# Kernel tuning notes

Hardware: AMD Instinct MI355X
Metric: run time of the kernel (lower is better)

Reference implementation:

```python
import jax, jax.numpy as jnp
from jax import lax

D_MODEL = 1024
BATCH = 8
SEQ = 4096
DEPTH = 2
DEC_BATCH = 16
DEC_SEQ = 32
PAST_LEN = 1024

EXPAND = 2
MIX_WIDTH = EXPAND * D_MODEL
N_A_LAYERS = DEPTH // 2
N_B_LAYERS = DEPTH - N_A_LAYERS
RWKV_HEAD = 64
RWKV_HEADS = MIX_WIDTH // RWKV_HEAD
DECAY_RANK = 64
ICLR_RANK = 64
SB_HEAD = 128
SB_HEADS = MIX_WIDTH // SB_HEAD
BLOCK_Q = 128
RMS_EPS = 1e-6
GN_EPS = 64e-5
L2_EPS = 1e-12


def rms_norm(x, g):
    xf = x.astype(jnp.float32)
    y = xf * lax.rsqrt(jnp.mean(xf * xf, axis=-1, keepdims=True) + RMS_EPS)
    return y.astype(x.dtype) * g


def ada_modulate(x, c, g, w_ada, b_ada):
    shift, scale, gate = jnp.split(c @ w_ada + b_ada, 3, axis=-1)
    h = rms_norm(x, g) * (1 + scale[:, None]) + shift[:, None]
    return h, gate[:, None]


def l2_normalize(x):
    xf = x.astype(jnp.float32)
    return (xf * lax.rsqrt(jnp.sum(xf * xf, axis=-1, keepdims=True) + L2_EPS)).astype(x.dtype)


def rwkv7_recurrence(r, decay, k, v, kk, a, s0):
    def step(s, inp):
        r_t, w_t, k_t, v_t, kk_t, a_t = inp
        s_kk = jnp.einsum('bhvk,bhk->bhv', s, kk_t)
        s = (s * w_t[:, :, None, :]
             - s_kk[..., None] * (kk_t * a_t)[:, :, None, :]
             + v_t[..., None] * k_t[:, :, None, :])
        return s, jnp.einsum('bhvk,bhk->bhv', s, r_t)
    xs = tuple(jnp.swapaxes(t.astype(jnp.float32), 0, 1) for t in (r, decay, k, v, kk, a))
    s_fin, ys = lax.scan(step, s0.astype(jnp.float32), xs)
    return jnp.swapaxes(ys, 0, 1).astype(v.dtype), s_fin.astype(s0.dtype)


def rwkv7_layer(x, c, shift_prev, s0, norm_g, ada_w, ada_b, w_in, mu_in, mu_w, mu_a,
                w0, w1, w2, a0, a1, a2, k_k, k_a, r_k, ln_g, ln_b, w_out):
    B, T, _ = x.shape
    h, gate = ada_modulate(x, c, norm_g, ada_w, ada_b)
    h_prev = jnp.concatenate([shift_prev[:, None].astype(h.dtype), h[:, :-1]], axis=1)
    dx = h_prev - h
    w_mu = (w_in.reshape(D_MODEL, 4, MIX_WIDTH) * mu_in.T[:, :, None]).reshape(D_MODEL, 4 * MIX_WIDTH)
    proj = jnp.concatenate([h, dx], axis=-1) @ jnp.concatenate([w_in, w_mu], axis=0)
    r, k, v, z = jnp.split(proj, 4, axis=-1)
    xw = h + dx * mu_w
    xa = h + dx * mu_a
    w_log = -jax.nn.softplus(-(w0 + jnp.tanh(xw @ w1) @ w2)) - 0.5
    decay = jnp.exp(-jnp.exp(w_log.astype(jnp.float32)))
    a = jax.nn.sigmoid(a0 + (xa @ a1) @ a2)
    heads = lambda t: t.reshape(B, T, RWKV_HEADS, RWKV_HEAD)
    r, k, v, a, decay = heads(r), heads(k), heads(v), heads(a), heads(decay)
    kk = l2_normalize(k * k_k.reshape(RWKV_HEADS, RWKV_HEAD))
    k = k * (1 + (a - 1) * k_a.reshape(RWKV_HEADS, RWKV_HEAD))
    y, s_new = rwkv7_recurrence(r, decay, k, v, kk, a, s0)
    yf = y.astype(jnp.float32)
    mean = jnp.mean(yf, axis=-1, keepdims=True)
    var = jnp.mean(jnp.square(yf - mean), axis=-1, keepdims=True)
    y = ((yf - mean) * lax.rsqrt(var + GN_EPS)).astype(y.dtype)
    y = y * ln_g.reshape(RWKV_HEADS, RWKV_HEAD) + ln_b.reshape(RWKV_HEADS, RWKV_HEAD)
    y = y + jnp.sum(r * k * r_k, axis=-1, keepdims=True) * v
    y = y.reshape(B, T, MIX_WIDTH) * jax.nn.silu(z)
    return x + gate * (y @ w_out), h[:, -1], s_new


def head_rms(x, g):
    xf = x.astype(jnp.float32)
    y = xf * lax.rsqrt(jnp.mean(xf * xf, axis=-1, keepdims=True) + RMS_EPS)
    return y.astype(x.dtype) * g


def shared_kv(x_mid, kv_norm_g, kv_w, k_gain):
    B, T, _ = x_mid.shape
    k, v = jnp.split(rms_norm(x_mid, kv_norm_g) @ kv_w, 2, axis=-1)
    k = head_rms(k.reshape(B, T, SB_HEADS, SB_HEAD), k_gain)
    return k, v.reshape(B, T, SB_HEADS, SB_HEAD)


def sb_block(q, k, v, q_start):
    Tq, Tk = q.shape[1], k.shape[1]
    z = jnp.einsum('bqhd,bkhd->bhqk', q, k).astype(jnp.float32) * (SB_HEAD ** -0.5)
    q_pos = q_start + jnp.arange(Tq)
    k_pos = jnp.arange(Tk)
    mask = k_pos[None, :] < q_pos[:, None]
    log_stay = jnp.where(mask, jax.nn.log_sigmoid(-z), 0.0)
    tail = lax.cumsum(log_stay, axis=3, reverse=True) - log_stay
    weights = jnp.where(mask, jnp.exp(jax.nn.log_sigmoid(z) + tail), 0.0)
    return jnp.einsum('bhqk,bkhd->bqhd', weights.astype(v.dtype), v)


def sb_sweep(q, k, v, offset):
    T = q.shape[1]
    outs = []
    for s in range(0, T, BLOCK_Q):
        e = min(s + BLOCK_Q, T)
        outs.append(sb_block(q[:, s:e], k[:, :offset + e], v[:, :offset + e], offset + s))
    return jnp.concatenate(outs, axis=1)


def sb_layer(x, c, k_all, v_all, offset, norm_g, ada_w, ada_b, w_in, q_gain, w_out):
    B, T, _ = x.shape
    h, gate = ada_modulate(x, c, norm_g, ada_w, ada_b)
    q, z = jnp.split(h @ w_in, 2, axis=-1)
    q = head_rms(q.reshape(B, T, SB_HEADS, SB_HEAD), q_gain)
    o = sb_sweep(q, k_all, v_all, offset).reshape(B, T, MIX_WIDTH)
    return x + gate * ((o * jax.nn.silu(z)) @ w_out)


def trunk(x, c, past_k, past_v, shift0, wkv0, p):
    new_shift, new_wkv = [], []
    k_new = v_new = k_all = v_all = None
    offset = 0 if past_k is None else past_k.shape[1]
    for layer in range(DEPTH):
        if layer < N_A_LAYERS:
            i = layer
            x, sh, s = rwkv7_layer(
                x, c, shift0[i], wkv0[i], p['a_norm_g'][i], p['a_ada_w'][i], p['a_ada_b'][i],
                p['a_w_in'][i], p['a_mu_in'][i], p['a_mu_w'][i], p['a_mu_a'][i],
                p['a_w0'][i], p['a_w1'][i], p['a_w2'][i], p['a_a0'][i], p['a_a1'][i], p['a_a2'][i],
                p['a_k_k'][i], p['a_k_a'][i], p['a_r_k'][i], p['a_ln_g'][i], p['a_ln_b'][i],
                p['a_w_out'][i])
            new_shift.append(sh)
            new_wkv.append(s)
            if layer == N_A_LAYERS - 1:
                k_new, v_new = shared_kv(x, p['kv_norm_g'], p['kv_w'], p['k_gain'])
                if past_k is None:
                    k_all, v_all = k_new, v_new
                else:
                    k_all = jnp.concatenate([past_k.astype(k_new.dtype), k_new], axis=1)
                    v_all = jnp.concatenate([past_v.astype(v_new.dtype), v_new], axis=1)
        else:
            j = layer - N_A_LAYERS
            x = sb_layer(x, c, k_all, v_all, offset, p['b_norm_g'][j], p['b_ada_w'][j],
                         p['b_ada_b'][j], p['b_w_in'][j], p['b_q_gain'][j], p['b_w_out'][j])
    return x, k_new, v_new, jnp.stack(new_wkv), jnp.stack(new_shift)


def setup_inputs(seed: int = 0) -> dict:
    key = jax.random.key(seed)
    ks = iter(jax.random.split(key, 48))
    f32 = jnp.float32
    nrm = lambda shape, s: jax.random.normal(next(ks), shape, f32) * s
    uni = lambda shape: jax.random.uniform(next(ks), shape, f32)
    D, E, NA, NB = D_MODEL, MIX_WIDTH, N_A_LAYERS, N_B_LAYERS
    return {
        'x_prompt': nrm((BATCH, SEQ, D), 1.0),
        'x_sample': nrm((DEC_BATCH, DEC_SEQ, D), 1.0),
        'cache_k': nrm((DEC_BATCH, PAST_LEN, SB_HEADS, SB_HEAD), 1.0),
        'cache_v': nrm((DEC_BATCH, PAST_LEN, SB_HEADS, SB_HEAD), 1.0),
        'state_wkv': nrm((NA, DEC_BATCH, RWKV_HEADS, RWKV_HEAD, RWKV_HEAD), RWKV_HEAD ** -0.5),
        'state_shift': nrm((NA, DEC_BATCH, D), 1.0),
        'c_prompt': nrm((BATCH, D), 1.0),
        'c_sample': nrm((DEC_BATCH, D), 1.0),
        'a_norm_g': 1.0 + nrm((NA, D), 0.05),
        'a_ada_w': nrm((NA, D, 3 * D), 0.5 * D ** -0.5),
        'a_ada_b': nrm((NA, 3 * D), 0.01),
        'a_w_in': nrm((NA, D, 4 * E), D ** -0.5),
        'a_mu_in': uni((NA, 4, D)),
        'a_mu_w': uni((NA, D)),
        'a_mu_a': uni((NA, D)),
        'a_w0': nrm((NA, E), 0.5),
        'a_w1': nrm((NA, D, DECAY_RANK), D ** -0.5),
        'a_w2': nrm((NA, DECAY_RANK, E), 0.5 * DECAY_RANK ** -0.5),
        'a_a0': nrm((NA, E), 0.5),
        'a_a1': nrm((NA, D, ICLR_RANK), D ** -0.5),
        'a_a2': nrm((NA, ICLR_RANK, E), 0.5 * ICLR_RANK ** -0.5),
        'a_k_k': 0.85 + nrm((NA, E), 0.05),
        'a_k_a': 1.0 + nrm((NA, E), 0.05),
        'a_r_k': nrm((NA, RWKV_HEADS, RWKV_HEAD), 0.1),
        'a_ln_g': 1.0 + nrm((NA, E), 0.05),
        'a_ln_b': nrm((NA, E), 0.01),
        'a_w_out': nrm((NA, E, D), E ** -0.5),
        'kv_norm_g': 1.0 + nrm((D,), 0.05),
        'kv_w': nrm((D, 2 * E), D ** -0.5),
        'k_gain': 1.0 + nrm((SB_HEAD,), 0.05),
        'b_norm_g': 1.0 + nrm((NB, D), 0.05),
        'b_ada_w': nrm((NB, D, 3 * D), 0.5 * D ** -0.5),
        'b_ada_b': nrm((NB, 3 * D), 0.01),
        'b_w_in': nrm((NB, D, 2 * E), D ** -0.5),
        'b_q_gain': 1.0 + nrm((NB, SB_HEAD), 0.05),
        'b_w_out': nrm((NB, E, D), E ** -0.5),
    }


def reference(x_prompt, x_sample, cache_k, cache_v, state_wkv, state_shift, c_prompt, c_sample,
              a_norm_g, a_ada_w, a_ada_b, a_w_in, a_mu_in, a_mu_w, a_mu_a, a_w0, a_w1, a_w2,
              a_a0, a_a1, a_a2, a_k_k, a_k_a, a_r_k, a_ln_g, a_ln_b, a_w_out,
              kv_norm_g, kv_w, k_gain,
              b_norm_g, b_ada_w, b_ada_b, b_w_in, b_q_gain, b_w_out):
    p = dict(a_norm_g=a_norm_g, a_ada_w=a_ada_w, a_ada_b=a_ada_b, a_w_in=a_w_in, a_mu_in=a_mu_in,
             a_mu_w=a_mu_w, a_mu_a=a_mu_a, a_w0=a_w0, a_w1=a_w1, a_w2=a_w2, a_a0=a_a0,
             a_a1=a_a1, a_a2=a_a2, a_k_k=a_k_k, a_k_a=a_k_a, a_r_k=a_r_k, a_ln_g=a_ln_g,
             a_ln_b=a_ln_b, a_w_out=a_w_out, kv_norm_g=kv_norm_g, kv_w=kv_w, k_gain=k_gain,
             b_norm_g=b_norm_g, b_ada_w=b_ada_w, b_ada_b=b_ada_b, b_w_in=b_w_in,
             b_q_gain=b_q_gain, b_w_out=b_w_out)
    bp = x_prompt.shape[0]
    shift0_p = jnp.zeros((N_A_LAYERS, bp, D_MODEL), x_prompt.dtype)
    wkv0_p = jnp.zeros((N_A_LAYERS, bp, RWKV_HEADS, RWKV_HEAD, RWKV_HEAD), x_prompt.dtype)
    y_prompt, k_prompt, v_prompt, wkv_prompt, shift_prompt = trunk(
        x_prompt, c_prompt, None, None, shift0_p, wkv0_p, p)
    y_sample, k_sample, v_sample, wkv_sample, shift_sample = trunk(
        x_sample, c_sample, cache_k, cache_v, state_shift, state_wkv, p)
    return (y_prompt, y_sample, k_prompt, v_prompt, wkv_prompt, shift_prompt,
            k_sample, v_sample, wkv_sample, shift_sample)
```

## Files before the change

kernel.hip:

```cpp
#include <hip/hip_runtime.h>
#include <hip/hip_cooperative_groups.h>
#include <cstdio>
namespace cg = cooperative_groups;

typedef unsigned short u16;
typedef short bf16x8 __attribute__((ext_vector_type(8)));
typedef short s16x4 __attribute__((ext_vector_type(4)));
typedef float f32x4 __attribute__((ext_vector_type(4)));
typedef float f32x2 __attribute__((ext_vector_type(2)));
typedef __bf16 bf16x2_t __attribute__((ext_vector_type(2)));
typedef _Float16 h2_t __attribute__((ext_vector_type(2)));

#define DEV __device__ __forceinline__

#define NTOK 33280
#define TP 32768
#define NTHREADS 512

#define OFF_Y_P 0
#define OFF_Y_S 33554432
#define OFF_K_P 34078720
#define OFF_V_P 101187584
#define OFF_WKV_P 168296448
#define OFF_SH_P 169345024
#define OFF_K_S 169353216
#define OFF_V_S 170401792
#define OFF_WKV_S 171450368
#define OFF_SH_S 173547520

#define SLOT 136314880ull
#define WS_W (7ull * SLOT)
#define WS_WT_IN (WS_W)
#define WS_WT_OUTA (WS_WT_IN + 16777216ull)
#define WS_WT_KV (WS_WT_OUTA + 4194304ull)
#define WS_WT_INB (WS_WT_KV + 8388608ull)
#define WS_WT_OUTB (WS_WT_INB + 8388608ull)
#define WS_W2T (WS_WT_OUTB + 4194304ull)
#define WS_A2T (WS_W2T + 262144ull)
#define WS_L1T (WS_A2T + 262144ull)
#define WS_MOD (WS_L1T + 524288ull)
#define WS_SH (WS_MOD + 589824ull)
#define WS_CTR (WS_SH + 49152ull)
#define WS_BAR (WS_CTR + 4096ull)
#define WS_END (WS_BAR + 256ull)
#define WS_H0 (6ull * SLOT)
#define WS_T (6ull * SLOT + 68157440ull)

struct Params {
  const float* in[36];
  float* out;
  char* ws;
};

enum { I_XP = 0, I_XS, I_CK, I_CV, I_SWKV, I_SSH, I_CP, I_CS, I_ANG, I_AADAW, I_AADAB, I_AWIN, I_AMUIN, I_AMUW, I_AMUA,
       I_AW0, I_AW1, I_AW2, I_AA0, I_AA1, I_AA2, I_AKK, I_AKA, I_ARK, I_ALNG, I_ALNB, I_AWOUT, I_KVNG, I_KVW, I_KGAIN,
       I_BNG, I_BADAW, I_BADAB, I_BWIN, I_BQG, I_BWOUT };

DEV int seq_of(int t) { return t < TP ? (t >> 12) : 8 + ((t - TP) >> 5); }
DEV bool seq_start(int t) { return t < TP ? ((t & 4095) == 0) : (((t - TP) & 31) == 0); }

DEV unsigned pack2(float a, float b) {
  f32x2 v = {a, b};
  bf16x2_t r = __builtin_convertvector(v, bf16x2_t);
  return *(unsigned*)&r;
}
DEV unsigned packh2(float a, float b) {
  f32x2 v = {a, b};
  h2_t r = __builtin_convertvector(v, h2_t);
  return *(unsigned*)&r;
}
DEV float bflo(unsigned w) { return __uint_as_float(w << 16); }
DEV float bfhi(unsigned w) { return __uint_as_float(w & 0xffff0000u); }
DEV void unpack8(const uint4& x, float* f) {
  f[0] = bflo(x.x); f[1] = bfhi(x.x); f[2] = bflo(x.y); f[3] = bfhi(x.y);
  f[4] = bflo(x.z); f[5] = bfhi(x.z); f[6] = bflo(x.w); f[7] = bfhi(x.w);
}
DEV float sigmoidf_(float x) { return 1.0f / (1.0f + __expf(-x)); }

template <int CTRL>
DEV float dppf(float x) {
  return __int_as_float(__builtin_amdgcn_update_dpp(0, __float_as_int(x), CTRL, 0xf, 0xf, true));
}
DEV float red4(float x) { x += dppf<0xB1>(x); x += dppf<0x4E>(x); return x; }
DEV float red8(float x) { x = red4(x); x += dppf<0x141>(x); return x; }
DEV float red16(float x) { x = red8(x); x += dppf<0x140>(x); return x; }
DEV float wave_sum(float x) {
#pragma unroll
  for (int o = 32; o >= 1; o >>= 1) x += __shfl_xor(x, o);
  return x;
}


#define SCHED_SLOT_OFF 147440
DEV int xcc_id() { return (int)(__builtin_amdgcn_s_getreg((3 << 11) | 20) & 0x7u); }
DEV unsigned* sched_ctr(const Params& p, int phase_slot, int list) { return (unsigned*)(p.ws + WS_CTR) + (phase_slot * 8 + list) * 16; }
DEV int sched_first(unsigned* ctr, char* smem) {
  int* slot = (int*)(smem + SCHED_SLOT_OFF);
  __syncthreads();
  if (threadIdx.x == 0) *slot = (int)atomicAdd(ctr, 1u);
  __syncthreads();
  return *slot;
}

DEV void group_sync(unsigned* bar, unsigned target) {
  __syncthreads();
  if (threadIdx.x == 0) {
    __hip_atomic_fetch_add(bar, 1u, __ATOMIC_RELAXED, __HIP_MEMORY_SCOPE_AGENT);
    while (__hip_atomic_load(bar, __ATOMIC_RELAXED, __HIP_MEMORY_SCOPE_AGENT) < target) __builtin_amdgcn_s_sleep(2);
  }
  __syncthreads();
}
DEV int sched_prefetch(unsigned* ctr) { return threadIdx.x == 0 ? (int)atomicAdd(ctr, 1u) : 0; }
DEV int sched_commit(int nxt, char* smem) {
  int* slot = (int*)(smem + SCHED_SLOT_OFF);
  __syncthreads();
  if (threadIdx.x == 0) *slot = nxt;
  __syncthreads();
  return *slot;
}

#define GEMM_STAGE_BYTES 49152

template <int AMODE>
DEV void gemm_main(f32x4 (&acc)[4][4], const u16* __restrict__ A, int lda, const u16* __restrict__ Bt, int ldb, int nk,
                   int m0, int n0, const float* __restrict__ mu, const u16* __restrict__ SH, char* smem) {
  const int tid = threadIdx.x, lane = tid & 63, wid = tid >> 6, wr = wid >> 1, wc = wid & 1, fr = lane & 15, fq = lane >> 4;
  const int lrow = tid >> 3, lch = tid & 7;
#pragma unroll
  for (int i = 0; i < 4; ++i)
#pragma unroll
    for (int j = 0; j < 4; ++j) acc[i][j] = (f32x4){0.f, 0.f, 0.f, 0.f};

  const u16* pa0; const u16* pa1; const u16* pa2; const u16* pa3;
  const u16* pp0 = nullptr;
  const int arow = 4 * lrow;
  {
    int m = m0 + arow;
    pa0 = A + (size_t)m * lda + lch * 8;
    pa1 = pa0 + lda; pa2 = pa1 + lda; pa3 = pa2 + lda;
    if (AMODE != 0) pp0 = seq_start(m) ? SH + seq_of(m) * 1024 + lch * 8 : pa0 - lda;
  }
  const u16* pb0 = Bt + (size_t)(n0 + lrow) * ldb + lch * 8;
  const u16* pb1 = pb0 + (size_t)64 * ldb;
  const int woffB = lrow * 128 + ((lch ^ ((lrow >> 1) & 7)) << 4);
  const int woffA0 = (arow + 0) * 128 + ((lch ^ (((arow + 0) >> 1) & 7)) << 4);
  const int woffA1 = (arow + 1) * 128 + ((lch ^ (((arow + 1) >> 1) & 7)) << 4);
  const int woffA2 = (arow + 2) * 128 + ((lch ^ (((arow + 2) >> 1) & 7)) << 4);
  const int woffA3 = (arow + 3) * 128 + ((lch ^ (((arow + 3) >> 1) & 7)) << 4);

  uint4 ra0, ra1, ra2, ra3, rp0, rb0, rb1;
  float4 mu0, mu1;
  rp0 = make_uint4(0, 0, 0, 0);
  mu0 = mu1 = make_float4(0, 0, 0, 0);

#define G_LOAD(kt)                                                                     \
  {                                                                                    \
    const int k0_ = (kt) * 64;                                                         \
    if (AMODE == 0) {                                                                  \
      ra0 = *(const uint4*)(pa0 + k0_); ra1 = *(const uint4*)(pa1 + k0_);              \
      ra2 = *(const uint4*)(pa2 + k0_); ra3 = *(const uint4*)(pa3 + k0_);              \
    } else if (AMODE == 1) {                                                           \
      ra0 = *(const uint4*)(pa0 + k0_); ra1 = *(const uint4*)(pa1 + k0_);              \
      ra2 = *(const uint4*)(pa2 + k0_); ra3 = *(const uint4*)(pa3 + k0_);              \
      rp0 = *(const uint4*)(pp0 + k0_);                                                \
      mu0 = *(const float4*)(mu + k0_ + lch * 8); mu1 = *(const float4*)(mu + k0_ + lch * 8 + 4); \
    } else {                                                                           \
      const int kk_ = k0_ & 1023;                                                      \
      ra0 = *(const uint4*)(pa0 + kk_); ra1 = *(const uint4*)(pa1 + kk_);              \
      ra2 = *(const uint4*)(pa2 + kk_); ra3 = *(const uint4*)(pa3 + kk_);              \
      if (k0_ >= 1024) rp0 = *(const uint4*)(pp0 + kk_);                               \
    }                                                                                  \
    rb0 = *(const uint4*)(pb0 + k0_); rb1 = *(const uint4*)(pb1 + k0_);                \
  }

#define G_XFORM(dst, a_, p_, kt)                                                       \
  {                                                                                    \
    if (AMODE == 0) dst = a_;                                                          \
    else if (AMODE == 1) {                                                             \
      float h_[8], q_[8]; unpack8(a_, h_); unpack8(p_, q_);                            \
      dst.x = pack2(h_[0] + mu0.x * (q_[0] - h_[0]), h_[1] + mu0.y * (q_[1] - h_[1])); \
      dst.y = pack2(h_[2] + mu0.z * (q_[2] - h_[2]), h_[3] + mu0.w * (q_[3] - h_[3])); \
      dst.z = pack2(h_[4] + mu1.x * (q_[4] - h_[4]), h_[5] + mu1.y * (q_[5] - h_[5])); \
      dst.w = pack2(h_[6] + mu1.z * (q_[6] - h_[6]), h_[7] + mu1.w * (q_[7] - h_[7])); \
    } else {                                                                           \
      if ((kt) * 64 >= 1024) {                                                         \
        float h_[8], q_[8]; unpack8(a_, h_); unpack8(p_, q_);                          \
        dst.x = pack2(q_[0] - h_[0], q_[1] - h_[1]); dst.y = pack2(q_[2] - h_[2], q_[3] - h_[3]); \
        dst.z = pack2(q_[4] - h_[4], q_[5] - h_[5]); dst.w = pack2(q_[6] - h_[6], q_[7] - h_[7]); \
      } else dst = a_;                                                                 \
    }                                                                                  \
  }

#define G_STORE(stage, kt)                                                             \
  {                                                                                    \
    char* sA_ = smem + (stage) * GEMM_STAGE_BYTES; char* sB_ = sA_ + 32768;            \
    uint4 v_;                                                                          \
    G_XFORM(v_, ra0, rp0, kt); *(uint4*)(sA_ + woffA0) = v_;                           \
    G_XFORM(v_, ra1, ra0, kt); *(uint4*)(sA_ + woffA1) = v_;                           \
    G_XFORM(v_, ra2, ra1, kt); *(uint4*)(sA_ + woffA2) = v_;                           \
// ... 206 lines not shown
    tile[kl * 65 + n4 + 0] = v.x * s; tile[kl * 65 + n4 + 1] = v.y * s;
    tile[kl * 65 + n4 + 2] = v.z * s; tile[kl * 65 + n4 + 3] = v.w * s;
  }
  __syncthreads();
  {
    int nl = tid >> 3, k8 = (tid & 7) * 8;
    uint4 o;
    o.x = pack2(tile[(k8 + 0) * 65 + nl], tile[(k8 + 1) * 65 + nl]);
    o.y = pack2(tile[(k8 + 2) * 65 + nl], tile[(k8 + 3) * 65 + nl]);
    o.z = pack2(tile[(k8 + 4) * 65 + nl], tile[(k8 + 5) * 65 + nl]);
    o.w = pack2(tile[(k8 + 6) * 65 + nl], tile[(k8 + 7) * 65 + nl]);
    *(uint4*)(dst + (size_t)(drow0 + n0 + nl) * dstride + dcol0 + k0 + k8) = o;
  }
  __syncthreads();
}

DEV void phase_prep(const Params& p, char* smem) {
  const int tid = threadIdx.x;
  char* ws = p.ws;
  if (blockIdx.x < 96) {
    float* cL = (float*)smem;
    float* red = (float*)(smem + 98304);
    for (int e = tid; e < 24 * 256; e += NTHREADS) {
      int s = e >> 8, k4 = (e & 255) * 4;
      float4 v = s < 8 ? *(const float4*)(p.in[I_CP] + s * 1024 + k4) : *(const float4*)(p.in[I_CS] + (s - 8) * 1024 + k4);
      *(float4*)(cL + s * 1024 + k4) = v;
    }
    __syncthreads();
    for (int item = blockIdx.x; item < 96; item += gridDim.x) {
      const int l = item / 48, j0 = (item % 48) * 64;
      const float* W = (l == 0 ? p.in[I_AADAW] : p.in[I_BADAW]);
      const float* bias = (l == 0 ? p.in[I_AADAB] : p.in[I_BADAB]);
      const int col = tid & 63, kg = tid >> 6;
      float acc[24];
#pragma unroll
      for (int s = 0; s < 24; ++s) acc[s] = 0.f;
      for (int k = kg * 128; k < kg * 128 + 128; ++k) {
        float w = W[(size_t)k * 3072 + j0 + col];
#pragma unroll
        for (int s = 0; s < 24; ++s) acc[s] += cL[s * 1024 + k] * w;
      }
#pragma unroll
      for (int s = 0; s < 24; ++s) red[(kg * 24 + s) * 64 + col] = acc[s];
      __syncthreads();
      float* mod = (float*)(ws + WS_MOD);
      for (int e = tid; e < 24 * 64; e += NTHREADS) {
        int s = e >> 6, c = e & 63;
        float t = bias[j0 + c];
#pragma unroll
        for (int g = 0; g < 8; ++g) t += red[(g * 24 + s) * 64 + c];
        mod[(size_t)(l * 24 + s) * 3072 + j0 + c] = t;
      }
      __syncthreads();
    }
  }
  if (blockIdx.x == 0) for (int e = tid; e < 1024; e += NTHREADS) ((unsigned*)(ws + WS_CTR))[e] = 0u;
  if (blockIdx.x == gridDim.x - 1) {
    u16* SH = (u16*)(ws + WS_SH);
    for (int e = tid; e < 24 * 1024; e += NTHREADS) {
      int s = e >> 10, k = e & 1023;
      float v = s < 8 ? 0.f : p.in[I_SSH][(s - 8) * 1024 + k];
      SH[e] = (u16)(pack2(v, 0.f) & 0xffff);
    }
  }
  const int NT_TOTAL = 2048 + 512 + 1024 + 1024 + 512 + 32 + 32 + 64;
  for (int t = blockIdx.x; t < NT_TOTAL; t += gridDim.x) {
    const float* src; int K, N; u16* dst; int dstride, drow0 = 0, dcol0 = 0; const float* scale = nullptr; int tt = t;
    if (tt < 2048) { src = p.in[I_AWIN]; K = 1024; N = 8192; dst = (u16*)(ws + WS_WT_IN); dstride = 1024; }
    else if ((tt -= 2048) < 512) { src = p.in[I_AWOUT]; K = 2048; N = 1024; dst = (u16*)(ws + WS_WT_OUTA); dstride = 2048; }
    else if ((tt -= 512) < 1024) { src = p.in[I_KVW]; K = 1024; N = 4096; dst = (u16*)(ws + WS_WT_KV); dstride = 1024; }
    else if ((tt -= 1024) < 1024) { src = p.in[I_BWIN]; K = 1024; N = 4096; dst = (u16*)(ws + WS_WT_INB); dstride = 1024; }
    else if ((tt -= 1024) < 512) { src = p.in[I_BWOUT]; K = 2048; N = 1024; dst = (u16*)(ws + WS_WT_OUTB); dstride = 2048; }
    else if ((tt -= 512) < 32) { src = p.in[I_AW2]; K = 64; N = 2048; dst = (u16*)(ws + WS_W2T); dstride = 64; }
    else if ((tt -= 32) < 32) { src = p.in[I_AA2]; K = 64; N = 2048; dst = (u16*)(ws + WS_A2T); dstride = 64; }
    else {
      tt -= 32;
      int job = tt >> 4; tt &= 15;
      K = 1024; N = 64; dst = (u16*)(ws + WS_L1T); dstride = 2048;
      src = (job < 2) ? p.in[I_AW1] : p.in[I_AA1];
      drow0 = (job < 2) ? 0 : 64;
      if (job & 1) { dcol0 = 1024; scale = (job < 2) ? p.in[I_AMUW] : p.in[I_AMUA]; }
    }
    const int ntn = N / 64;
    const int kt = tt / ntn, nt = tt % ntn;
    transpose_tile(src, N, kt * 64, nt * 64, scale, dst, dstride, drow0, dcol0, smem);
  }
}

DEV void phase_norm0(const Params& p) {
  const int lane = threadIdx.x & 63, wid = threadIdx.x >> 6;
  const float* mod = (const float*)(p.ws + WS_MOD);
  u16* H0 = (u16*)(p.ws + WS_H0);
  const float* g = p.in[I_ANG];
  for (int t = blockIdx.x * 8 + wid; t < NTOK; t += gridDim.x * 8) {
    const float* x = t < TP ? p.in[I_XP] + (size_t)t * 1024 : p.in[I_XS] + (size_t)(t - TP) * 1024;
    const int s = seq_of(t);
    const float* md = mod + (size_t)s * 3072;
    float4 v[4];
    float ss = 0.f;
#pragma unroll
    for (int i = 0; i < 4; ++i) {
      v[i] = *(const float4*)(x + lane * 4 + 256 * i);
      ss += v[i].x * v[i].x + v[i].y * v[i].y + v[i].z * v[i].z + v[i].w * v[i].w;
    }
    ss = wave_sum(ss);
    const float rstd = rsqrtf(ss * (1.0f / 1024.0f) + 1e-6f);
    bool last = t < TP ? ((t & 4095) == 4095) : (((t - TP) & 31) == 31);
    float* so = t < TP ? p.out + OFF_SH_P + (t >> 12) * 1024 : p.out + OFF_SH_S + ((t - TP) >> 5) * 1024;
#pragma unroll
    for (int i = 0; i < 4; ++i) {
      const int c = lane * 4 + 256 * i;
      float4 gg = *(const float4*)(g + c), sh = *(const float4*)(md + c), sc = *(const float4*)(md + 1024 + c);
      float4 h;
      h.x = v[i].x * rstd * gg.x * (1.f + sc.x) + sh.x;
      h.y = v[i].y * rstd * gg.y * (1.f + sc.y) + sh.y;
      h.z = v[i].z * rstd * gg.z * (1.f + sc.z) + sh.z;
      h.w = v[i].w * rstd * gg.w * (1.f + sc.w) + sh.w;
      uint2 o; o.x = pack2(h.x, h.y); o.y = pack2(h.z, h.w);
      *(uint2*)(H0 + (size_t)t * 1024 + c) = o;
      if (last) *(float4*)(so + c) = h;
    }
  }
}

DEV void phase_proj0_lora(const Params& p, char* smem) {
  const int tid = threadIdx.x, lane = tid & 63, wid = tid >> 6, fr = lane & 15, fq = lane >> 4;
  const int wr = wid >> 1, wc = wid & 1;
  char* ws = p.ws;
  const u16* H0 = (const u16*)(ws + WS_H0);
  const u16* SH = (const u16*)(ws + WS_SH);
  u16* T = (u16*)(ws + WS_T);
  const int xcc0 = xcc_id();
  int nxt;
  f32x4 acc[4][4];
  for (int ls = 0; ls < 8; ++ls) {
  const int xcd = (xcc0 + ls) & 7;
  unsigned* ctr = sched_ctr(p, 0, xcd);
  for (int li = sched_first(ctr, smem); li < 17; li = sched_commit(nxt, smem)) {
    nxt = sched_prefetch(ctr);
    const int lmt = xcd + 8 * li;
    if (lmt >= 130) continue;
    const int m0 = lmt * 256;
    gemm_main<2>(acc, H0, 1024, (const u16*)(ws + WS_L1T), 2048, 32, m0, 0, nullptr, SH, smem);
#pragma unroll
    for (int i = 0; i < 4; ++i)
#pragma unroll
      for (int j = 0; j < 4; ++j) {
        const int m = m0 + wr * 64 + i * 16 + fr, n = wc * 64 + j * 16 + fq * 4;
        f32x4 v = acc[i][j];
        if (wc == 0) { v[0] = tanhf(v[0]); v[1] = tanhf(v[1]); v[2] = tanhf(v[2]); v[3] = tanhf(v[3]); }
        uint2 o; o.x = pack2(v[0], v[1]); o.y = pack2(v[2], v[3]);
        *(uint2*)(T + (size_t)m * 128 + n) = o;
      }
    __threadfence_block();
    __syncthreads();
    for (int nt = 0; nt < 32; ++nt) {
      const int which = nt >> 4, n0 = (nt & 15) * 128;
      gemm_main<0>(acc, T + which * 64, 128, (const u16*)(ws + (which ? WS_A2T : WS_W2T)), 64, 1, m0, n0, nullptr, nullptr, smem);
      const float* bias = which ? p.in[I_AA0] : p.in[I_AW0];
      u16* dst = (u16*)(ws + (which ? 5ull : 4ull) * SLOT);
      const float sc = which ? 1.0f : -0.60653066f;
#pragma unroll
      for (int i = 0; i < 4; ++i)
#pragma unroll
        for (int j = 0; j < 4; ++j) {
          const int m = m0 + wr * 64 + i * 16 + fr, n = n0 + wc * 64 + j * 16 + fq * 4;
          float4 b4 = *(const float4*)(bias + n);
          f32x4 v = acc[i][j];
          float s0 = sc * sigmoidf_(v[0] + b4.x), s1 = sc * sigmoidf_(v[1] + b4.y), s2 = sc * sigmoidf_(v[2] + b4.z), s3 = sc * sigmoidf_(v[3] + b4.w);
          uint2 o; o.x = pack2(s0, s1); o.y = pack2(s2, s3);
          *(uint2*)(dst + (size_t)m * 2048 + n) = o;
        }
    }
  }
  }
}

DEV void phase_proj0_main(const Params& p, char* smem) {
  const int tid = threadIdx.x, lane = tid & 63, wid = tid >> 6, fr = lane & 15, fq = lane >> 4;
  const int wr = wid >> 2, wc = wid & 3;
  char* ws = p.ws;
  const u16* H0 = (const u16*)(ws + WS_H0);
  const u16* SH = (const u16*)(ws + WS_SH);
  const int xcc0 = xcc_id();
  int nxt;
  f32x4 acc[8][4];
  for (int ls = 0; ls < 8; ++ls) {
  const int xcd = (xcc0 + ls) & 7;
  unsigned* ctr = sched_ctr(p, 4, xcd);
  for (int q = sched_first(ctr, smem); q < 520; q = sched_commit(nxt, smem)) {
    nxt = sched_prefetch(ctr);
    const int mt = q >> 2, nt = 4 * xcd + (q & 3);
    const int part = nt >> 3;
    const int m0 = mt * 256, n0 = nt * 256;
    gemm_main256<1>(acc, H0, 1024, (const u16*)(ws + WS_WT_IN), 1024, 16, m0, n0, p.in[I_AMUIN] + part * 1024, SH, smem);
    u16* dst = (u16*)(ws + (size_t)part * SLOT);
    const int nb = n0 - part * 2048;
#pragma unroll
    for (int i = 0; i < 8; ++i)
#pragma unroll
      for (int j = 0; j < 4; ++j) {
        const int m = m0 + wr * 128 + i * 16 + fr, n = nb + wc * 64 + j * 16 + fq * 4;
        f32x4 v = acc[i][j];
        uint2 o; o.x = pack2(v[0], v[1]); o.y = pack2(v[2], v[3]);
        *(uint2*)(dst + (size_t)m * 2048 + n) = o;
      }
  }
  }
}

DEV void phase_proj0(const Params& p, char* smem) {
  phase_proj0_lora(p, smem);
  phase_proj0_main(p, smem);
}

DEV void phase_scan(const Params& p, char* smem) {
  const int tid = threadIdx.x, lane = tid & 63, wid = tid >> 6;
  u16* Hkk = (u16*)smem;
  u16* Hw = Hkk + 4096;
  u16* Hb = Hw + 4096;
  u16* Hk = Hb + 4096;
  u16* Hwr = Hk + 4096;
  unsigned* Hv2 = (unsigned*)(smem + 40960);
  float* LY = (float*)(smem + 57344);
  float* Lbon = LY + 8192;
  float* Lsc = Lbon + 64;
  char* ws = p.ws;
  const u16* gR = (const u16*)(ws + 0 * SLOT);
  const u16* gK = (const u16*)(ws + 1 * SLOT);
  const u16* gV = (const u16*)(ws + 2 * SLOT);
  const u16* gZ = (const u16*)(ws + 3 * SLOT);
  const u16* gW = (const u16*)(ws + 4 * SLOT);
  const u16* gA = (const u16*)(ws + 5 * SLOT);
  u16* YG = (u16*)(ws + 6 * SLOT);
  const int tt = tid >> 3, c8 = (tid & 7) * 8;
  const int srow = tid >> 3, kc = tid & 7;

  for (int item = blockIdx.x; item < 768; item += gridDim.x) {
    int h, tok0, nsteps; const float* sinit; float* sout;
    if (item < 256) { h = item & 31; tok0 = (item >> 5) * 4096; nsteps = 4096; sinit = nullptr; sout = p.out + OFF_WKV_P + (size_t)item * 4096; }
    else { int it = item - 256; h = it & 31; tok0 = TP + (it >> 5) * 32; nsteps = 32; sinit = p.in[I_SWKV] + (size_t)it * 4096; sout = p.out + OFF_WKV_S + (size_t)it * 4096; }
    const int nch = (nsteps + 63) >> 6;
    const int col0 = h * 64 + c8;
    float ckk[8], cka[8], crk[8], clg[8], clb[8];
    {
      float4 t0, t1;
      t0 = *(const float4*)(p.in[I_AKK] + col0); t1 = *(const float4*)(p.in[I_AKK] + col0 + 4);
      ckk[0] = t0.x; ckk[1] = t0.y; ckk[2] = t0.z; ckk[3] = t0.w; ckk[4] = t1.x; ckk[5] = t1.y; ckk[6] = t1.z; ckk[7] = t1.w;
      t0 = *(const float4*)(p.in[I_AKA] + col0); t1 = *(const float4*)(p.in[I_AKA] + col0 + 4);
      cka[0] = t0.x; cka[1] = t0.y; cka[2] = t0.z; cka[3] = t0.w; cka[4] = t1.x; cka[5] = t1.y; cka[6] = t1.z; cka[7] = t1.w;
      t0 = *(const float4*)(p.in[I_ARK] + col0); t1 = *(const float4*)(p.in[I_ARK] + col0 + 4);
      crk[0] = t0.x; crk[1] = t0.y; crk[2] = t0.z; crk[3] = t0.w; crk[4] = t1.x; crk[5] = t1.y; crk[6] = t1.z; crk[7] = t1.w;
      t0 = *(const float4*)(p.in[I_ALNG] + col0); t1 = *(const float4*)(p.in[I_ALNG] + col0 + 4);
      clg[0] = t0.x; clg[1] = t0.y; clg[2] = t0.z; clg[3] = t0.w; clg[4] = t1.x; clg[5] = t1.y; clg[6] = t1.z; clg[7] = t1.w;
      t0 = *(const float4*)(p.in[I_ALNB] + col0); t1 = *(const float4*)(p.in[I_ALNB] + col0 + 4);
      clb[0] = t0.x; clb[1] = t0.y; clb[2] = t0.z; clb[3] = t0.w; clb[4] = t1.x; clb[5] = t1.y; clb[6] = t1.z; clb[7] = t1.w;
    }
    h2_t sa_, sb_, sc_, sd_;
    if (sinit) {
      float4 a = *(const float4*)(sinit + srow * 64 + kc * 8), b = *(const float4*)(sinit + srow * 64 + kc * 8 + 4);
      sa_ = (h2_t){(_Float16)a.x, (_Float16)a.y}; sb_ = (h2_t){(_Float16)a.z, (_Float16)a.w};
      sc_ = (h2_t){(_Float16)b.x, (_Float16)b.y}; sd_ = (h2_t){(_Float16)b.z, (_Float16)b.w};
    } else {
      sa_ = sb_ = sc_ = sd_ = (h2_t){(_Float16)0.f, (_Float16)0.f};
    }
    uint4 cr, ck, cv, cz, cw, ca;
#define SCAN_LOAD(c)                                                                   \
    {                                                                                  \
      const int tl_ = (c) * 64 + tt;                                                   \
      if (tl_ < nsteps) {                                                              \
        const size_t o_ = (size_t)(tok0 + tl_) * 2048 + col0;                          \
        cr = *(const uint4*)(gR + o_); ck = *(const uint4*)(gK + o_); cv = *(const uint4*)(gV + o_); \
        cz = *(const uint4*)(gZ + o_); cw = *(const uint4*)(gW + o_); ca = *(const uint4*)(gA + o_); \
      } else { cr = ck = cv = cz = cw = ca = make_uint4(0, 0, 0, 0); }                 \
    }
    SCAN_LOAD(0);
    for (int c = 0; c < nch; ++c) {
      uint4 zc = cz;
      {
        float r[8], k[8], v[8], lw[8], a[8];
        unpack8(cr, r); unpack8(ck, k); unpack8(cv, v); unpack8(cw, lw); unpack8(ca, a);
        float kkv[8], kp[8], w[8], bon = 0.f, ss = 0.f, kr = 0.f;
#pragma unroll
        for (int j = 0; j < 8; ++j) {
          kkv[j] = k[j] * ckk[j]; ss += kkv[j] * kkv[j];
          kp[j] = k[j] * (1.f + (a[j] - 1.f) * cka[j]);
          bon += r[j] * kp[j] * crk[j];
          kr += r[j] * kp[j];
          w[j] = __expf(lw[j]);
        }
        ss = red8(ss); bon = red8(bon); kr = red8(kr);
        const float inv = rsqrtf(ss + 1e-12f);
        float bb[8], br = 0.f;
#pragma unroll
        for (int j = 0; j < 8; ++j) { kkv[j] *= inv; bb[j] = kkv[j] * a[j]; br += bb[j] * r[j]; }
        br = red8(br);
        const int ho = tt * 64 + c8;
        *(uint4*)(Hkk + ho) = make_uint4(packh2(kkv[0], kkv[1]), packh2(kkv[2], kkv[3]), packh2(kkv[4], kkv[5]), packh2(kkv[6], kkv[7]));
        *(uint4*)(Hb + ho) = make_uint4(packh2(bb[0], bb[1]), packh2(bb[2], bb[3]), packh2(bb[4], bb[5]), packh2(bb[6], bb[7]));
        *(uint4*)(Hw + ho) = make_uint4(packh2(w[0], w[1]), packh2(w[2], w[3]), packh2(w[4], w[5]), packh2(w[6], w[7]));
        *(uint4*)(Hk + ho) = make_uint4(packh2(kp[0], kp[1]), packh2(kp[2], kp[3]), packh2(kp[4], kp[5]), packh2(kp[6], kp[7]));
        *(uint4*)(Hwr + ho) = make_uint4(packh2(w[0] * r[0], w[1] * r[1]), packh2(w[2] * r[2], w[3] * r[3]), packh2(w[4] * r[4], w[5] * r[5]), packh2(w[6] * r[6], w[7] * r[7]));
        *(uint4*)(Hv2 + ho) = make_uint4(packh2(v[0], v[0]), packh2(v[1], v[1]), packh2(v[2], v[2]), packh2(v[3], v[3]));
        *(uint4*)(Hv2 + ho + 4) = make_uint4(packh2(v[4], v[4]), packh2(v[5], v[5]), packh2(v[6], v[6]), packh2(v[7], v[7]));
        if ((tid & 7) == 0) { Lbon[tt] = bon; *(float2*)(Lsc + tt * 2) = make_float2(br, kr); }
      }
      __syncthreads();
      if (c + 1 < nch) SCAN_LOAD(c + 1);
      {
        const int nT = min(64, nsteps - c * 64);
        const u16* pk = Hkk + kc * 8; const u16* pw = Hw + kc * 8; const u16* pb = Hb + kc * 8;
        const u16* pkp = Hk + kc * 8; const u16* pwr = Hwr + kc * 8; const unsigned* pv = Hv2 + srow;
        float* py = LY + srow * 2;
#define SCAN_LD(S, o)                                                                  \
        S##kk = *(const uint4*)(pk + (o)); S##w = *(const uint4*)(pw + (o)); S##b = *(const uint4*)(pb + (o)); \
        S##k = *(const uint4*)(pkp + (o)); S##wr = *(const uint4*)(pwr + (o)); S##v = pv[(o)];
#define H2(x) (*(const h2_t*)&(x))
#define SCAN_UPD(sreg, S, c)                                                           \
        sreg = __builtin_elementwise_fma(sreg, H2(S##w.c), __builtin_elementwise_fma(-n_, H2(S##b.c), H2(S##v) * H2(S##k.c)));
#define SCAN_STEP(S, o)                                                                \
        {                                                                              \
          float d = __builtin_amdgcn_fdot2(sa_, H2(S##kk.x), 0.f, false);              \
          float e = __builtin_amdgcn_fdot2(sa_, H2(S##wr.x), 0.f, false);              \
          d = __builtin_amdgcn_fdot2(sb_, H2(S##kk.y), d, false); e = __builtin_amdgcn_fdot2(sb_, H2(S##wr.y), e, false); \
          d = __builtin_amdgcn_fdot2(sc_, H2(S##kk.z), d, false); e = __builtin_amdgcn_fdot2(sc_, H2(S##wr.z), e, false); \
          d = __builtin_amdgcn_fdot2(sd_, H2(S##kk.w), d, false); e = __builtin_amdgcn_fdot2(sd_, H2(S##wr.w), e, false); \
          d += dppf<0xB1>(d); e += dppf<0xB1>(e);                                      \
          d += dppf<0x4E>(d); e += dppf<0x4E>(e);                                      \
          d += dppf<0x141>(d); e += dppf<0x141>(e);                                    \
          const unsigned nu_ = packh2(d, d);                                           \
          const h2_t n_ = H2(nu_);                                                     \
          SCAN_UPD(sa_, S, x) SCAN_UPD(sb_, S, y) SCAN_UPD(sc_, S, z) SCAN_UPD(sd_, S, w) \
          if (kc == 0) *(float2*)(py + 2 * (o)) = make_float2(e, d);                   \
        }
        uint4 Akk, Aw, Ab, Ak, Awr, Bkk, Bw, Bb, Bk, Bwr; unsigned Av, Bv;
        SCAN_LD(A, 0);
        for (int t = 0; t < nT; t += 2) {
          SCAN_LD(B, (t + 1) * 64);
          SCAN_STEP(A, t * 64);
          SCAN_LD(A, (t + 2) * 64);
          SCAN_STEP(B, (t + 1) * 64);
        }
#undef SCAN_UPD
#undef H2
#undef SCAN_LD
#undef SCAN_STEP
      }
      __syncthreads();
      {
        const int tl = c * 64 + tt;
        if (tl < nsteps) {
          float y[8], z[8];
          const float2 sc = *(const float2*)(Lsc + tt * 2);
          const uint4 va = *(const uint4*)(Hv2 + tt * 64 + c8), vb = *(const uint4*)(Hv2 + tt * 64 + c8 + 4);
          float vv[8];
          { const unsigned vu[8] = {va.x, va.y, va.z, va.w, vb.x, vb.y, vb.z, vb.w};
#pragma unroll
            for (int j = 0; j < 8; ++j) { h2_t t_ = *(const h2_t*)&vu[j]; vv[j] = (float)t_[0]; } }
#pragma unroll
          for (int q = 0; q < 4; ++q) {
            const float4 ed = *(const float4*)(LY + tt * 128 + (c8 + 2 * q) * 2);
            y[2 * q] = ed.x - ed.y * sc.x + vv[2 * q] * sc.y;
            y[2 * q + 1] = ed.z - ed.w * sc.x + vv[2 * q + 1] * sc.y;
          }
          float sm = y[0] + y[1] + y[2] + y[3] + y[4] + y[5] + y[6] + y[7];
          sm = red8(sm);
          const float mean = sm * (1.f / 64.f);
          float vs = 0.f;
#pragma unroll
          for (int j = 0; j < 8; ++j) { y[j] -= mean; vs += y[j] * y[j]; }
          vs = red8(vs);
          const float rstd = rsqrtf(vs * (1.f / 64.f) + 64e-5f);
          const float bon = Lbon[tt];
          unpack8(zc, z);
          float o[8];
#pragma unroll
          for (int j = 0; j < 8; ++j) {
            float t = y[j] * rstd * clg[j] + clb[j] + bon * vv[j];
            o[j] = t * z[j] * sigmoidf_(z[j]);
          }
          uint4 ov; ov.x = pack2(o[0], o[1]); ov.y = pack2(o[2], o[3]); ov.z = pack2(o[4], o[5]); ov.w = pack2(o[6], o[7]);
          *(uint4*)(YG + (size_t)(tok0 + tl) * 2048 + col0) = ov;
        }
      }
      __syncthreads();
    }
#undef SCAN_LOAD
    *(float4*)(sout + srow * 64 + kc * 8) = make_float4((float)sa_[0], (float)sa_[1], (float)sb_[0], (float)sb_[1]);
    *(float4*)(sout + srow * 64 + kc * 8 + 4) = make_float4((float)sc_[0], (float)sc_[1], (float)sd_[0], (float)sd_[1]);
  }
}

template <int LAYER>
DEV void outproj_store(const Params& p, const float* mod, float* xmid, int m, int n, f32x4 v) {
  const float* gate = mod + (size_t)seq_of(m) * 3072 + 2048;
  float4 g4 = *(const float4*)(gate + n);
  if (LAYER == 0) {
    const float* xr = m < TP ? p.in[I_XP] + (size_t)m * 1024 : p.in[I_XS] + (size_t)(m - TP) * 1024;
    float4 x4 = *(const float4*)(xr + n);
    *(float4*)(xmid + (size_t)m * 1024 + n) = make_float4(x4.x + g4.x * v[0], x4.y + g4.y * v[1], x4.z + g4.z * v[2], x4.w + g4.w * v[3]);
  } else {
    float4 x4 = *(const float4*)(xmid + (size_t)m * 1024 + n);
    float* yo = m < TP ? p.out + OFF_Y_P + (size_t)m * 1024 : p.out + OFF_Y_S + (size_t)(m - TP) * 1024;
    *(float4*)(yo + n) = make_float4(x4.x + g4.x * v[0], x4.y + g4.y * v[1], x4.z + g4.z * v[2], x4.w + g4.w * v[3]);
  }
}

template <int LAYER>
DEV void phase_outproj_main(const Params& p, char* smem) {
  const int tid = threadIdx.x, lane = tid & 63, wid = tid >> 6, wr = wid >> 2, wc = wid & 3, fr = lane & 15, fq = lane >> 4;
  char* ws = p.ws;
  const u16* A = (const u16*)(ws + 6 * SLOT);
  const u16* Bt = (const u16*)(ws + (LAYER == 0 ? WS_WT_OUTA : WS_WT_OUTB));
  const float* mod = (const float*)(ws + WS_MOD) + (size_t)LAYER * 24 * 3072;
  float* xmid = (float*)(ws + 0 * SLOT);
  f32x4 acc[8][4];
  const int xcc0 = xcc_id();
  int nxt;
  for (int ls = 0; ls < 8; ++ls) {
    const int xcd = (xcc0 + ls) & 7;
    unsigned* ctr = sched_ctr(p, LAYER == 0 ? 1 : 3, xcd);
    for (int li = sched_first(ctr, smem); li < 64; li = sched_commit(nxt, smem)) {
      nxt = sched_prefetch(ctr);
      const int item = 64 * xcd + li;
      const int m0 = (item >> 2) * 256, n0 = (item & 3) * 256;
      gemm_main256_dma(acc, A, 2048, Bt, 2048, 32, m0, n0, smem);
#pragma unroll
      for (int i = 0; i < 8; ++i)
#pragma unroll
        for (int j = 0; j < 4; ++j)
          outproj_store<LAYER>(p, mod, xmid, m0 + wr * 128 + i * 16 + fr, n0 + wc * 64 + j * 16 + fq * 4, acc[i][j]);
    }
  }
}
// ... 383 lines not shown
```

Before: 3.913 ms.

## Fuse decay and ICLR LoRA up-projections into the RWKV scan

The second-stage LoRA GEMMs that produced the decay (w) and in-context learning rate (a) tensors are no longer run in the projection phase and written to workspace. Instead, each scan block holds its head's 64x64 slices of the up-projection weights in registers and computes w and a per 64-token chunk from the small tanh/linear intermediate T using MFMA. The bias, sigmoid and scale are applied in the scan. This removes the large write and re-read of two full-width bf16 tensors, at the cost of extra MFMA work, LDS traffic and a barrier on the sequential scan's critical path. The T buffer is also moved to a different workspace slot.

```diff
diff --git a/kernel.hip b/kernel.hip
--- a/kernel.hip
+++ b/kernel.hip
@@ -44,7 +44,7 @@
 #define WS_BAR (WS_CTR + 4096ull)
 #define WS_END (WS_BAR + 256ull)
 #define WS_H0 (6ull * SLOT)
-#define WS_T (6ull * SLOT + 68157440ull)
+#define WS_T (4ull * SLOT)
 
 struct Params {
   const float* in[36];
@@ -557,26 +557,6 @@
         uint2 o; o.x = pack2(v[0], v[1]); o.y = pack2(v[2], v[3]);
         *(uint2*)(T + (size_t)m * 128 + n) = o;
       }
-    __threadfence_block();
-    __syncthreads();
-    for (int nt = 0; nt < 32; ++nt) {
-      const int which = nt >> 4, n0 = (nt & 15) * 128;
-      gemm_main<0>(acc, T + which * 64, 128, (const u16*)(ws + (which ? WS_A2T : WS_W2T)), 64, 1, m0, n0, nullptr, nullptr, smem);
-      const float* bias = which ? p.in[I_AA0] : p.in[I_AW0];
-      u16* dst = (u16*)(ws + (which ? 5ull : 4ull) * SLOT);
-      const float sc = which ? 1.0f : -0.60653066f;
-#pragma unroll
-      for (int i = 0; i < 4; ++i)
-#pragma unroll
-        for (int j = 0; j < 4; ++j) {
-          const int m = m0 + wr * 64 + i * 16 + fr, n = n0 + wc * 64 + j * 16 + fq * 4;
-          float4 b4 = *(const float4*)(bias + n);
-          f32x4 v = acc[i][j];
-          float s0 = sc * sigmoidf_(v[0] + b4.x), s1 = sc * sigmoidf_(v[1] + b4.y), s2 = sc * sigmoidf_(v[2] + b4.z), s3 = sc * sigmoidf_(v[3] + b4.w);
-          uint2 o; o.x = pack2(s0, s1); o.y = pack2(s2, s3);
-          *(uint2*)(dst + (size_t)m * 2048 + n) = o;
-        }
-    }
   }
   }
 }
@@ -630,13 +610,16 @@
   float* LY = (float*)(smem + 57344);
   float* Lbon = LY + 8192;
   float* Lsc = Lbon + 64;
+  float* Lwa = Lsc + 128;
   char* ws = p.ws;
   const u16* gR = (const u16*)(ws + 0 * SLOT);
   const u16* gK = (const u16*)(ws + 1 * SLOT);
   const u16* gV = (const u16*)(ws + 2 * SLOT);
   const u16* gZ = (const u16*)(ws + 3 * SLOT);
-  const u16* gW = (const u16*)(ws + 4 * SLOT);
-  const u16* gA = (const u16*)(ws + 5 * SLOT);
+  const u16* gT = (const u16*)(ws + WS_T);
+  const u16* W2T = (const u16*)(ws + WS_W2T);
+  const u16* A2T = (const u16*)(ws + WS_A2T);
+  const int fr = lane & 15, fq = lane >> 4, lmt = wid & 3, lnh = wid >> 2;
   u16* YG = (u16*)(ws + 6 * SLOT);
   const int tt = tid >> 3, c8 = (tid & 7) * 8;
   const int srow = tid >> 3, kc = tid & 7;
@@ -661,6 +644,22 @@
       t0 = *(const float4*)(p.in[I_ALNB] + col0); t1 = *(const float4*)(p.in[I_ALNB] + col0 + 4);
       clb[0] = t0.x; clb[1] = t0.y; clb[2] = t0.z; clb[3] = t0.w; clb[4] = t1.x; clb[5] = t1.y; clb[6] = t1.z; clb[7] = t1.w;
     }
+    float cw0[8], ca0[8];
+    {
+      float4 t0 = *(const float4*)(p.in[I_AW0] + col0), t1 = *(const float4*)(p.in[I_AW0] + col0 + 4);
+      cw0[0] = t0.x; cw0[1] = t0.y; cw0[2] = t0.z; cw0[3] = t0.w; cw0[4] = t1.x; cw0[5] = t1.y; cw0[6] = t1.z; cw0[7] = t1.w;
+      t0 = *(const float4*)(p.in[I_AA0] + col0); t1 = *(const float4*)(p.in[I_AA0] + col0 + 4);
+      ca0[0] = t0.x; ca0[1] = t0.y; ca0[2] = t0.z; ca0[3] = t0.w; ca0[4] = t1.x; ca0[5] = t1.y; ca0[6] = t1.z; ca0[7] = t1.w;
+    }
+    bf16x8 w2f[2][2], a2f[2][2];
+#pragma unroll
+    for (int n2 = 0; n2 < 2; ++n2)
+#pragma unroll
+      for (int ks = 0; ks < 2; ++ks) {
+        const size_t o_ = (size_t)(h * 64 + lnh * 32 + n2 * 16 + fr) * 64 + ks * 32 + fq * 8;
+        w2f[n2][ks] = *(const bf16x8*)(W2T + o_);
+        a2f[n2][ks] = *(const bf16x8*)(A2T + o_);
+      }
     h2_t sa_, sb_, sc_, sd_;
     if (sinit) {
       float4 a = *(const float4*)(sinit + srow * 64 + kc * 8), b = *(const float4*)(sinit + srow * 64 + kc * 8 + 4);
@@ -669,22 +668,54 @@
     } else {
       sa_ = sb_ = sc_ = sd_ = (h2_t){(_Float16)0.f, (_Float16)0.f};
     }
-    uint4 cr, ck, cv, cz, cw, ca;
+    uint4 cr, ck, cv, cz;
+    bf16x8 t1f[2], t2f[2];
 #define SCAN_LOAD(c)                                                                   \
     {                                                                                  \
       const int tl_ = (c) * 64 + tt;                                                   \
       if (tl_ < nsteps) {                                                              \
         const size_t o_ = (size_t)(tok0 + tl_) * 2048 + col0;                          \
         cr = *(const uint4*)(gR + o_); ck = *(const uint4*)(gK + o_); cv = *(const uint4*)(gV + o_); \
-        cz = *(const uint4*)(gZ + o_); cw = *(const uint4*)(gW + o_); ca = *(const uint4*)(gA + o_); \
-      } else { cr = ck = cv = cz = cw = ca = make_uint4(0, 0, 0, 0); }                 \
+        cz = *(const uint4*)(gZ + o_);                                                 \
+      } else { cr = ck = cv = cz = make_uint4(0, 0, 0, 0); }                           \
+      const int tm_ = (c) * 64 + lmt * 16 + fr;                                        \
+      if (tm_ < nsteps) {                                                              \
+        const u16* tp_ = gT + (size_t)(tok0 + tm_) * 128 + fq * 8;                     \
+        t1f[0] = *(const bf16x8*)(tp_); t1f[1] = *(const bf16x8*)(tp_ + 32);           \
+        t2f[0] = *(const bf16x8*)(tp_ + 64); t2f[1] = *(const bf16x8*)(tp_ + 96);      \
+      } else { t1f[0] = t1f[1] = t2f[0] = t2f[1] = (bf16x8){0, 0, 0, 0, 0, 0, 0, 0}; } \
     }
     SCAN_LOAD(0);
     for (int c = 0; c < nch; ++c) {
+      {
+#pragma unroll
+        for (int n2 = 0; n2 < 2; ++n2) {
+          f32x4 xw = {0.f, 0.f, 0.f, 0.f}, xa = {0.f, 0.f, 0.f, 0.f};
+          xw = __builtin_amdgcn_mfma_f32_16x16x32_bf16(w2f[n2][0], t1f[0], xw, 0, 0, 0);
+          xw = __builtin_amdgcn_mfma_f32_16x16x32_bf16(w2f[n2][1], t1f[1], xw, 0, 0, 0);
+          xa = __builtin_amdgcn_mfma_f32_16x16x32_bf16(a2f[n2][0], t2f[0], xa, 0, 0, 0);
+          xa = __builtin_amdgcn_mfma_f32_16x16x32_bf16(a2f[n2][1], t2f[1], xa, 0, 0, 0);
+          const int o_ = (lmt * 16 + fr) * 64 + lnh * 32 + n2 * 16 + fq * 4;
+          *(float4*)(Lwa + o_) = make_float4(xw[0], xw[1], xw[2], xw[3]);
+          *(float4*)(Lwa + 4096 + o_) = make_float4(xa[0], xa[1], xa[2], xa[3]);
+        }
+      }
+      __syncthreads();
       uint4 zc = cz;
       {
         float r[8], k[8], v[8], lw[8], a[8];
-        unpack8(cr, r); unpack8(ck, k); unpack8(cv, v); unpack8(cw, lw); unpack8(ca, a);
+        unpack8(cr, r); unpack8(ck, k); unpack8(cv, v);
+        {
+          const float4 x0 = *(const float4*)(Lwa + tt * 64 + c8), x1 = *(const float4*)(Lwa + tt * 64 + c8 + 4);
+          const float4 y0 = *(const float4*)(Lwa + 4096 + tt * 64 + c8), y1 = *(const float4*)(Lwa + 4096 + tt * 64 + c8 + 4);
+          const float xw_[8] = {x0.x, x0.y, x0.z, x0.w, x1.x, x1.y, x1.z, x1.w};
+          const float xa_[8] = {y0.x, y0.y, y0.z, y0.w, y1.x, y1.y, y1.z, y1.w};
+#pragma unroll
+          for (int j = 0; j < 8; ++j) {
+            lw[j] = -0.60653066f * sigmoidf_(cw0[j] + xw_[j]);
+            a[j] = sigmoidf_(ca0[j] + xa_[j]);
+          }
+        }
         float kkv[8], kp[8], w[8], bon = 0.f, ss = 0.f, kr = 0.f;
 #pragma unroll
         for (int j = 0; j < 8; ++j) {
```

New measurement: 3.908 ms. No clear change (-0.1%).
